# Kernel tuning notes

Measured on AMD Instinct MI355X. Metric: run time of the kernel, lower is better.

## Reference

```python
"""One hybrid decoder layer (Hymba-style parallel head groups) with DeepNorm post-normalisation.

Input  x: (BATCH, SEQ, D_MODEL) float32 residual stream.
Output  : (BATCH, SEQ, D_MODEL).

Per layer:
  proj = x @ W_in  (one combined projection; columns split among head groups)
    group A (8 heads): differential attention, partial rotary (first quarter of each sub-head dims)
    group B (8 heads): MoBA block-sparse attention (blocks of 256, top-3 past blocks + own causal block,
                       selected blocks gathered), partial rotary (first quarter of head dims)
  mix = concat(A, B) @ W_out
  x = LayerNorm(alpha * x + mix)
  ffn = W_down( silu(causal_dwconv3(x W_gate)) * (x W_val) )
  x = LayerNorm(alpha * x + ffn)
"""
import math
import jax, jax.numpy as jnp
from jax import lax
import numpy as np

D_MODEL = 2048
BATCH = 4
SEQ = 4096
DEPTH = 1

HEAD_DIM = 128
N_HEADS_TOTAL = D_MODEL // HEAD_DIM
N_DIFF_HEADS = N_HEADS_TOTAL // 2
N_MOBA_HEADS = N_HEADS_TOTAL - N_DIFF_HEADS
DIFF_SUB = HEAD_DIM // 2
DIFF_W = N_DIFF_HEADS * HEAD_DIM
MOBA_W = N_MOBA_HEADS * HEAD_DIM
MIX_W = DIFF_W + MOBA_W
IN_COLS = 3 * DIFF_W + 3 * MOBA_W
ROPE_THETA = 500000.0
ROT_FRACTION = 4
MOBA_BLOCK = 256
MOBA_TOPK = 3
MOBA_Q_CHUNK = 32
DIFF_Q_CHUNK = 128
FFN_DIM = 5632
CONV_W = 3
LN_EPS = 1e-5
RMS_EPS = 1e-5
DEEPNORM_ALPHA = (2.0 * DEPTH) ** 0.25
DEEPNORM_BETA = (8.0 * DEPTH) ** -0.25
DIFF_SCALE = DIFF_SUB ** -0.5
MOBA_SCALE = HEAD_DIM ** -0.5


def rope_tables(seq, rot_dim):
    inv = 1.0 / (ROPE_THETA ** (jnp.arange(0, rot_dim, 2, dtype=jnp.float32) / rot_dim))
    pos = jnp.arange(seq, dtype=jnp.float32)
    ang = pos[:, None] * inv[None, :]
    return jnp.cos(ang), jnp.sin(ang)


def apply_partial_rope(x, cos, sin):
    half = cos.shape[-1]
    rot = 2 * half
    x1, x2, xp = x[..., :half], x[..., half:rot], x[..., rot:]
    c = cos.astype(x.dtype)
    s = sin.astype(x.dtype)
    return jnp.concatenate([x1 * c - x2 * s, x2 * c + x1 * s, xp], axis=-1)


def layer_norm(x, g, b):
    xf = x.astype(jnp.float32)
    mu = jnp.mean(xf, axis=-1, keepdims=True)
    var = jnp.mean(jnp.square(xf - mu), axis=-1, keepdims=True)
    y = (xf - mu) * lax.rsqrt(var + LN_EPS)
    return (y * g.astype(jnp.float32) + b.astype(jnp.float32)).astype(x.dtype)


def diff_attention(q, k, v, lam, lam_init, subln_g, cos, sin):
    B, S = q.shape[0], q.shape[1]
    H = N_DIFF_HEADS
    q = q.reshape(B, S, H, 2, DIFF_SUB).transpose(0, 2, 3, 1, 4)
    k = k.reshape(B, S, H, 2, DIFF_SUB).transpose(0, 2, 3, 1, 4)
    v = v.reshape(B, S, H, HEAD_DIM).transpose(0, 2, 1, 3)
    q = apply_partial_rope(q, cos, sin)
    k = apply_partial_rope(k, cos, sin)
    C = DIFF_Q_CHUNK
    nq = S // C
    q_blocks = jnp.moveaxis(q.reshape(B, H, 2, nq, C, DIFF_SUB), 3, 0)
    kpos = jnp.arange(S)

    def one_block(args):
        q_blk, i = args
        s = jnp.einsum('bhjcd,bhjkd->bhjck', q_blk, k,
                       preferred_element_type=jnp.float32) * DIFF_SCALE
        qpos = i * C + jnp.arange(C)
        s = jnp.where(kpos[None, :] <= qpos[:, None], s, -jnp.inf)
        p = jax.nn.softmax(s, axis=-1)
        a = p[:, :, 0] - lam * p[:, :, 1]
        return jnp.einsum('bhck,bhkd->bhcd', a.astype(v.dtype), v)

    o = lax.map(one_block, (q_blocks, jnp.arange(nq)))
    o = jnp.moveaxis(o, 0, 2).reshape(B, H, S, HEAD_DIM)
    of = o.astype(jnp.float32)
    of = of * lax.rsqrt(jnp.mean(jnp.square(of), axis=-1, keepdims=True) + RMS_EPS)
    of = of * subln_g.astype(jnp.float32) * (1.0 - lam_init)
    return of.astype(v.dtype).transpose(0, 2, 1, 3).reshape(B, S, DIFF_W)


def moba_attention(q, k, v, cos, sin):
    B, S = q.shape[0], q.shape[1]
    H = N_MOBA_HEADS
    q = q.reshape(B, S, H, HEAD_DIM).transpose(0, 2, 1, 3)
    k = k.reshape(B, S, H, HEAD_DIM).transpose(0, 2, 1, 3)
    v = v.reshape(B, S, H, HEAD_DIM).transpose(0, 2, 1, 3)
    q = apply_partial_rope(q, cos, sin)
    k = apply_partial_rope(k, cos, sin)
    NB = -(-S // MOBA_BLOCK)
    S_pad = NB * MOBA_BLOCK
    K_SEL = min(MOBA_TOPK, NB)
    pad = ((0, 0), (0, 0), (0, S_pad - S), (0, 0))
    k_pad = jnp.pad(k, pad)
    v_pad = jnp.pad(v, pad)
    kb = k_pad.reshape(B, H, NB, MOBA_BLOCK, HEAD_DIM)
    vb = v_pad.reshape(B, H, NB, MOBA_BLOCK, HEAD_DIM)
    counts = jnp.minimum(MOBA_BLOCK, S - jnp.arange(NB) * MOBA_BLOCK).astype(jnp.float32)
    kmean = jnp.sum(kb.astype(jnp.float32), axis=3) / counts[None, None, :, None]
    gate = jnp.einsum('bhsd,bhnd->bhsn', q.astype(jnp.float32), kmean)
    qblk = jnp.arange(S) // MOBA_BLOCK
    past = jnp.arange(NB)[None, :] < qblk[:, None]
    gate = jnp.where(past, gate, -jnp.inf)
    top_val, top_idx = lax.top_k(gate, K_SEL)
    top_valid = jnp.isfinite(top_val)

    C = MOBA_Q_CHUNK
    nc = S // C
    q_c = jnp.moveaxis(q.reshape(B, H, nc, C, HEAD_DIM), 2, 0)
    idx_c = jnp.moveaxis(top_idx.reshape(B, H, nc, C, K_SEL), 2, 0)
    val_c = jnp.moveaxis(top_valid.reshape(B, H, nc, C, K_SEL), 2, 0)
    bi = jnp.arange(B)[:, None, None, None]
    hi = jnp.arange(H)[None, :, None, None]

    def one_chunk(args):
        qc, ic, vc, i = args
        start = i * C
        blk_start = (start // MOBA_BLOCK) * MOBA_BLOCK
        k_own = lax.dynamic_slice_in_dim(k_pad, blk_start, MOBA_BLOCK, axis=2)
        v_own = lax.dynamic_slice_in_dim(v_pad, blk_start, MOBA_BLOCK, axis=2)
        qpos = start + jnp.arange(C)
        kpos = blk_start + jnp.arange(MOBA_BLOCK)
        s_own = jnp.einsum('bhcd,bhkd->bhck', qc, k_own,
                           preferred_element_type=jnp.float32) * MOBA_SCALE
        s_own = jnp.where(kpos[None, :] <= qpos[:, None], s_own, -jnp.inf)
        k_sel = kb[bi, hi, ic]
        v_sel = vb[bi, hi, ic]
        s_sel = jnp.einsum('bhcd,bhcjkd->bhcjk', qc, k_sel,
                           preferred_element_type=jnp.float32) * MOBA_SCALE
        s_sel = jnp.where(vc[..., None], s_sel, -jnp.inf)
        s_sel = s_sel.reshape(B, H, C, K_SEL * MOBA_BLOCK)
        p = jax.nn.softmax(jnp.concatenate([s_own, s_sel], axis=-1), axis=-1)
        p_own = p[..., :MOBA_BLOCK].astype(v.dtype)
        p_sel = p[..., MOBA_BLOCK:].reshape(B, H, C, K_SEL, MOBA_BLOCK).astype(v.dtype)
        return (jnp.einsum('bhck,bhkd->bhcd', p_own, v_own)
                + jnp.einsum('bhcjk,bhcjkd->bhcd', p_sel, v_sel))

    o = lax.map(one_chunk, (q_c, idx_c, val_c, jnp.arange(nc)))
    o = jnp.moveaxis(o, 0, 2).reshape(B, H, S, HEAD_DIM)
    return o.transpose(0, 2, 1, 3).reshape(B, S, MOBA_W)


def conv_ffn(h, w_up, conv_w, conv_b, w_down):
    u = h @ w_up
    g, val = u[..., :FFN_DIM], u[..., FFN_DIM:]
    S = h.shape[1]
    gp = jnp.pad(g, ((0, 0), (CONV_W - 1, 0), (0, 0)))
    gc = conv_b + sum(conv_w[j] * gp[:, j:j + S] for j in range(CONV_W))
    return (jax.nn.silu(gc) * val) @ w_down


def setup_inputs(seed: int = 0) -> dict:
    key = jax.random.key(seed)
    ks = jax.random.split(key, 16)
    f32 = jnp.float32
    x = jax.random.normal(ks[0], (BATCH, SEQ, D_MODEL), f32)
    w_in = jax.random.normal(ks[1], (DEPTH, D_MODEL, IN_COLS), f32) * D_MODEL ** -0.5
    col_scale = np.ones((IN_COLS,), np.float32)
    col_scale[2 * DIFF_W:3 * DIFF_W] = DEEPNORM_BETA
    col_scale[3 * DIFF_W + 2 * MOBA_W:] = DEEPNORM_BETA
    w_in = w_in * jnp.asarray(col_scale)
    lambda_q1 = jax.random.normal(ks[2], (DEPTH, DIFF_SUB), f32) * 0.1
    lambda_k1 = jax.random.normal(ks[3], (DEPTH, DIFF_SUB), f32) * 0.1
    lambda_q2 = jax.random.normal(ks[4], (DEPTH, DIFF_SUB), f32) * 0.1
    lambda_k2 = jax.random.normal(ks[5], (DEPTH, DIFF_SUB), f32) * 0.1
    subln_g = 1.0 + 0.02 * jax.random.normal(ks[6], (DEPTH, HEAD_DIM), f32)
    w_out = jax.random.normal(ks[7], (DEPTH, MIX_W, D_MODEL), f32) * (MIX_W ** -0.5 * DEEPNORM_BETA)
    ln1_g = 1.0 + 0.02 * jax.random.normal(ks[8], (DEPTH, D_MODEL), f32)
    ln1_b = 0.02 * jax.random.normal(ks[9], (DEPTH, D_MODEL), f32)
    w_up = jax.random.normal(ks[10], (DEPTH, D_MODEL, 2 * FFN_DIM), f32) * (D_MODEL ** -0.5 * DEEPNORM_BETA)
    conv_w = jax.random.normal(ks[11], (DEPTH, CONV_W, FFN_DIM), f32) * CONV_W ** -0.5
    conv_b = 0.02 * jax.random.normal(ks[12], (DEPTH, FFN_DIM), f32)
    w_down = jax.random.normal(ks[13], (DEPTH, FFN_DIM, D_MODEL), f32) * (FFN_DIM ** -0.5 * DEEPNORM_BETA)
    ln2_g = 1.0 + 0.02 * jax.random.normal(ks[14], (DEPTH, D_MODEL), f32)
    ln2_b = 0.02 * jax.random.normal(ks[15], (DEPTH, D_MODEL), f32)
    return {"x": x, "w_in": w_in, "lambda_q1": lambda_q1, "lambda_k1": lambda_k1,
            "lambda_q2": lambda_q2, "lambda_k2": lambda_k2, "subln_g": subln_g,
            "w_out": w_out, "ln1_g": ln1_g, "ln1_b": ln1_b, "w_up": w_up,
            "conv_w": conv_w, "conv_b": conv_b, "w_down": w_down,
            "ln2_g": ln2_g, "ln2_b": ln2_b}


def reference(x, w_in, lambda_q1, lambda_k1, lambda_q2, lambda_k2, subln_g, w_out,
              ln1_g, ln1_b, w_up, conv_w, conv_b, w_down, ln2_g, ln2_b):
    S = x.shape[1]
    cos_d, sin_d = rope_tables(S, DIFF_SUB // ROT_FRACTION)
    cos_m, sin_m = rope_tables(S, HEAD_DIM // ROT_FRACTION)
    h = x
    for l in range(DEPTH):
        lam_init = 0.8 - 0.6 * math.exp(-0.3 * l)
        lam = (jnp.exp(jnp.sum(lambda_q1[l].astype(jnp.float32) * lambda_k1[l].astype(jnp.float32)))
               - jnp.exp(jnp.sum(lambda_q2[l].astype(jnp.float32) * lambda_k2[l].astype(jnp.float32)))
               + lam_init)
        proj = h @ w_in[l]
        o0 = 0
        q_d = proj[..., o0:o0 + DIFF_W]; o0 += DIFF_W
        k_d = proj[..., o0:o0 + DIFF_W]; o0 += DIFF_W
        v_d = proj[..., o0:o0 + DIFF_W]; o0 += DIFF_W
        q_m = proj[..., o0:o0 + MOBA_W]; o0 += MOBA_W
        k_m = proj[..., o0:o0 + MOBA_W]; o0 += MOBA_W
        v_m = proj[..., o0:o0 + MOBA_W]
        a_out = diff_attention(q_d, k_d, v_d, lam, lam_init, subln_g[l], cos_d, sin_d)
        b_out = moba_attention(q_m, k_m, v_m, cos_m, sin_m)
        mix = jnp.concatenate([a_out, b_out], axis=-1) @ w_out[l]
        h = layer_norm(DEEPNORM_ALPHA * h + mix, ln1_g[l], ln1_b[l])
        f = conv_ffn(h, w_up[l], conv_w[l], conv_b[l], w_down[l])
        h = layer_norm(DEEPNORM_ALPHA * h + f, ln2_g[l], ln2_b[l])
    return h
```

## Files before the change

kernel.hip:

```cpp
#include <hip/hip_runtime.h>
#include <hip/hip_cooperative_groups.h>
#include <cstdio>
#include <cstdint>
#include <cmath>
namespace cg = cooperative_groups;
#ifndef MK_N_LAUNCHES
#define MK_N_LAUNCHES 1
#endif
namespace pg8 {
#define PG8_LAS __attribute__((address_space(3)))
typedef unsigned short bf16_t;
typedef short bf16x8 __attribute__((ext_vector_type(8)));
typedef float f32x4 __attribute__((ext_vector_type(4)));
typedef unsigned u32x4 __attribute__((ext_vector_type(4)));
constexpr int BM = 256, BK = 64, HALF = 128, HTB = HALF * BK * 2  , STAGE_BYTES = 8 * HTB, NXCD = 8, WGM = 8;

__host__ __device__ __forceinline__ int lds_byte(int r, int c) { const int st = (r >> 4) * 2 + (c >> 5), rr = r & 15, cc = c & 31, ob = rr * 64 + cc * 2; return st * 1024 + (ob ^ (((ob >> 9) & 1) << 5)); }
__host__ __device__ __forceinline__ void stage_rc(int b, int& R, int& C) { const int st = b / 1024, sb = b % 1024, swz = sb ^ (((sb >> 9) & 1) << 5); R = (st >> 1) * 16 + swz / 64; C = (st & 1) * 32 + (swz % 64) / 2; }
__host__ __device__ __forceinline__ int perm32(int rho) { const int n = rho >> 4, i = rho & 15; return 8 * (i >> 2) + 4 * n + (i & 3); }

struct Unit { int pm, pn; };
struct Gemm { const bf16_t* A; const bf16_t* Bt; int M, N, K, lda; };

struct StaticOrder {
// ... 54 lines not shown
                bf16_t* rowp = O + (size_t)r * 6144 + col0;
#pragma unroll
                for (int bj = 0; bj < 2; ++bj) {
                    f32x4 v0 = acc[ai][bj][m][0], v1 = acc[ai][bj][m][1];
                    if (ropeD) {
                        f32x4 p0, p1;
#pragma unroll
                        for (int e = 0; e < 4; ++e) { p0[e] = __shfl_xor(v0[e], 16); p1[e] = __shfl_xor(v1[e], 16); }
                        const f32x4 sg0 = (fq == 0) ? -s0 : s0, sg1 = (fq == 0) ? -s1 : s1;
                        const f32x4 n0 = v0 * c0 + p0 * sg0, n1 = v1 * c1 + p1 * sg1;
                        if (fq < 2) { v0 = n0; v1 = n1; }
                    } else if (ropeM) {
                        f32x4 p0, p1;
#pragma unroll
                        for (int e = 0; e < 4; ++e) { p0[e] = __shfl_xor(v0[e], 32); p1[e] = __shfl_xor(v1[e], 32); }
                        const f32x4 sg0 = (fq < 2) ? -s0 : s0, sg1 = (fq < 2) ? -s1 : s1;
                        v0 = v0 * c0 + p0 * sg0; v1 = v1 * c1 + p1 * sg1;
                    }
                    v0 = v0 * sc; v1 = v1 * sc;
                    ks[bj][0] += v0; ks[bj][1] += v1;
                    u32x4 w; w.x = pk_bf16(v0[0], v0[1]); w.y = pk_bf16(v0[2], v0[3]); w.z = pk_bf16(v1[0], v1[1]); w.w = pk_bf16(v1[2], v1[3]);
                    *(u32x4*)(rowp + bj * HALF) = w;
                }
            }
        if (region == 4) {
#pragma unroll
            for (int bj = 0; bj < 2; ++bj)
#pragma unroll
                for (int n = 0; n < 2; ++n)
#pragma unroll
                    for (int e = 0; e < 4; ++e) { float v = ks[bj][n][e]; v += __shfl_xor(v, 1); v += __shfl_xor(v, 2); v += __shfl_xor(v, 4); v += __shfl_xor(v, 8); ks[bj][n][e] = v; }
            if (fr == 0) {
                float* kp = kpart + (size_t)(u.pm * 2 + wr) * 1024 + (col0 - 4096);
#pragma unroll
                for (int bj = 0; bj < 2; ++bj) { *(f32x4*)(kp + bj * HALF) = ks[bj][0]; *(f32x4*)(kp + bj * HALF + 4) = ks[bj][1]; }
            }
        }
    }
};

struct EpiResid {
    static constexpr bool PERM = false, AFTER_DRAIN = false;
    const float* base; float* out; int ldc; float alpha;
    __device__ __forceinline__ void operator()(const f32x4 (&acc)[2][2][4][2], const Unit& u, int wr, int wc, int fr, int fq) const {
        const int col0 = u.pn * BM + wc * 32 + 4 * fq;
#pragma unroll
        for (int ai = 0; ai < 2; ++ai)
#pragma unroll
            for (int m = 0; m < 4; ++m) { const size_t off = (size_t)(u.pm * BM + ai * HALF + wr * 64 + m * 16 + fr) * ldc + col0;
#pragma unroll
                for (int bj = 0; bj < 2; ++bj)
#pragma unroll
                    for (int n = 0; n < 2; ++n) { const f32x4 bs = *(const f32x4*)(base + off + bj * HALF + n * 16); *(f32x4*)(out + off + bj * HALF + n * 16) = bs * alpha + acc[ai][bj][m][n]; } }
    }
};

template <class Epi, class Sched, bool ALIGN_EPI = false, bool SP2 = false>
__device__ __forceinline__ void gemm_phase(PG8_LAS unsigned char* lds, const Gemm g, const Sched& S, const Epi& E) {
    const int tid = threadIdx.x, wid = __builtin_amdgcn_readfirstlane(tid >> 6), lane = tid & 63, wr = wid >> 2, wc = wid & 3, fr = lane & 15, fq = lane >> 4;
    const int K = g.K, nt = K / BK;
    unsigned voffA[2], voffB[2];
#pragma unroll
    for (int i = 0; i < 2; ++i) { int R, C; stage_rc(tid * 16 + i * 8192, R, C); const int Rb = Epi::PERM ? ((R & ~31) + perm32(R & 31)) : R;
        voffA[i] = (unsigned)(R * g.lda + C) * 2u; voffB[i] = (unsigned)(Rb * K + C) * 2u; }
    const size_t kstep = (size_t)(BK * 2);
    const size_t hstepB = (size_t)HALF * K * 2, hstepA = (size_t)HALF * g.lda * 2;
    const size_t tstepB = 2 * hstepB, tstepA = 2 * hstepA;
    const unsigned ldsw = (unsigned)wid * 1024u;
    const int aoff = lds_byte(wr * 64 + fr, fq * 8), boff = lds_byte(wc * 32 + fr, fq * 8);
#define PG8_SA(b, h) (((b) * 2 + (h)) * HTB)
#define PG8_SB(b, h) ((4 + (b) * 2 + (h)) * HTB)
#define PG8_STAGE(bufoff, gbase, voff) do { _Pragma("unroll") for (int _i = 0; _i < 2; ++_i) \
        __builtin_amdgcn_global_load_lds((const unsigned*)((const char*)(gbase) + (voff)[_i]), (PG8_LAS unsigned*)(lds + (bufoff) + ldsw + _i * 8192), 16, 0, 0); } while (0)
#define PG8_LDA(dst, b, h) do { _Pragma("unroll") for (int m = 0; m < 4; ++m) _Pragma("unroll") for (int k = 0; k < 2; ++k) dst[m][k] = *(const PG8_LAS bf16x8*)(lds + PG8_SA(b, h) + aoff + m * 2048 + k * 1024); } while (0)
#define PG8_LDB(dst, b, h) do { _Pragma("unroll") for (int n = 0; n < 2; ++n) _Pragma("unroll") for (int k = 0; k < 2; ++k) dst[n][k] = *(const PG8_LAS bf16x8*)(lds + PG8_SB(b, h) + boff + n * 2048 + k * 1024); } while (0)
#define PG8_MMA(ai, bj, At, Bt) do { __builtin_amdgcn_s_setprio(1); _Pragma("unroll") for (int m = 0; m < 4; ++m) _Pragma("unroll") for (int n = 0; n < 2; ++n) _Pragma("unroll") for (int k = 0; k < 2; ++k) \
        acc[ai][bj][m][n] = __builtin_amdgcn_mfma_f32_16x16x32_bf16(Bt[n][k], At[m][k], acc[ai][bj][m][n], 0, 0, 0); __builtin_amdgcn_s_setprio(0); } while (0)
#define PG8_WAIT_V(n) asm volatile("s_waitcnt vmcnt(" #n ")" ::: "memory")
#define PG8_WAIT_L(n) asm volatile("s_waitcnt lgkmcnt(" #n ")" ::: "memory")
#define PG8_BAR __builtin_amdgcn_s_barrier()
#define PG8_SCHED __builtin_amdgcn_sched_barrier(0)
    Unit cur, nxt; int ui = 0;
    if (!S.next(0, cur)) return;
    f32x4 acc[2][2][4][2];
#pragma unroll
    for (int a = 0; a < 2; ++a)
#pragma unroll
        for (int b = 0; b < 2; ++b)
#pragma unroll
            for (int m = 0; m < 4; ++m)
#pragma unroll
                for (int n = 0; n < 2; ++n) acc[a][b][m][n] = (f32x4){0.f, 0.f, 0.f, 0.f};
    bf16x8 At[4][2], B0[2][2], B1[2][2];
    const char* cA = (const char*)g.A + (size_t)cur.pm * tstepA; const char* cB = (const char*)g.Bt + (size_t)cur.pn * tstepB;
    S.a_ready(cur);
    if constexpr (SP2) {
        PG8_STAGE(PG8_SB(0, 0), cB, voffB); PG8_STAGE(PG8_SB(0, 1), cB + hstepB, voffB); PG8_STAGE(PG8_SA(0, 0), cA, voffA); PG8_STAGE(PG8_SA(0, 1), cA + hstepA, voffA);
        if (wr == 1) PG8_BAR;
        PG8_WAIT_V(2); PG8_BAR;
        PG8_STAGE(PG8_SB(1, 0), cB + kstep, voffB); PG8_STAGE(PG8_SA(1, 0), cA + kstep, voffA); PG8_STAGE(PG8_SB(1, 1), cB + hstepB + kstep, voffB);
        PG8_WAIT_V(6); PG8_BAR;
    } else {
        PG8_STAGE(PG8_SB(0, 0), cB, voffB); PG8_STAGE(PG8_SA(0, 0), cA, voffA); PG8_STAGE(PG8_SB(0, 1), cB + hstepB, voffB); PG8_STAGE(PG8_SA(0, 1), cA + hstepA, voffA);
        if (wr == 1) PG8_BAR;
        PG8_WAIT_V(4); PG8_BAR;
        PG8_STAGE(PG8_SB(1, 0), cB + kstep, voffB); PG8_STAGE(PG8_SA(1, 0), cA + kstep, voffA); PG8_STAGE(PG8_SB(1, 1), cB + hstepB + kstep, voffB);
// ... 231 lines not shown
#pragma unroll
      for (int s = 0; s < 8; ++s) qf[s] = *(const bf16x8*)(qp + 16 * s); }
    const bf16_t* Kg = P + rowbase * PITCH + 4096 + h * 128; const bf16_t* Vg = P + rowbase * PITCH + 5120 + h * 128;
    LAS float* km = (LAS float*)(lds + OFF_KM);
    for (int idx = tid; idx < blk * 128; idx += 512) { const int n = idx >> 7, d = idx & 127; const float* kp = kpart + (size_t)((b * 16 + n) * 2) * 1024 + h * 128 + d; km[idx] = kp[0] + kp[1024]; }
    TileRegs R;
    tile_load(R, Kg + (size_t)(256 * blk) * PITCH, Vg + (size_t)(256 * blk) * PITCH, tid); tile_store(R, lds + OFF_K, lds + OFF_V, tid);
    __syncthreads();
    unsigned selmask = 0u;
    {
        float tv0 = -INFINITY, tv1 = -INFINITY, tv2 = -INFINITY; int ti0 = -1, ti1 = -1, ti2 = -1;
        for (int n = 0; n < blk; ++n) {
            float part = 0.f;
#pragma unroll
            for (int s = 0; s < 8; ++s) { const LAS float* kp = km + n * 128 + 16 * s + 8 * hi; const f32x4 ka = *(const LAS f32x4*)kp, kc = *(const LAS f32x4*)(kp + 4);
                part += bf2f(qf[s][0]) * ka[0] + bf2f(qf[s][1]) * ka[1] + bf2f(qf[s][2]) * ka[2] + bf2f(qf[s][3]) * ka[3] + bf2f(qf[s][4]) * kc[0] + bf2f(qf[s][5]) * kc[1] + bf2f(qf[s][6]) * kc[2] + bf2f(qf[s][7]) * kc[3]; }
            const float tot = xsum32(part);
            if (tot > tv0) { tv2 = tv1; ti2 = ti1; tv1 = tv0; ti1 = ti0; tv0 = tot; ti0 = n; }
            else if (tot > tv1) { tv2 = tv1; ti2 = ti1; tv1 = tot; ti1 = n; }
            else if (tot > tv2) { tv2 = tot; ti2 = n; }
        }
        if (ti0 >= 0) selmask |= 1u << ti0; if (ti1 >= 0) selmask |= 1u << ti1; if (ti2 >= 0) selmask |= 1u << ti2;
    }
    f32x16 o[4];
#pragma unroll
    for (int d = 0; d < 4; ++d)
#pragma unroll
        for (int r = 0; r < 16; ++r) o[d][r] = 0.f;
    float m = NEG, l = 0.f;
    const int NT = 4 + 4 * blk;
    for (int t = 0; t < NT; ++t) {
        const int cur = t & 1;
        if (t + 1 < NT) { const int t1 = t + 1; const int key0n = (t1 < 4) ? 256 * blk + 64 * t1 : 64 * (t1 - 4); tile_load(R, Kg + (size_t)key0n * PITCH, Vg + (size_t)key0n * PITCH, tid); }
        bool doit, causal, sel; int qd;
        if (t < 4) { const int kr = 64 * t, qr0 = 32 * wid; doit = kr <= qr0 + 31; causal = kr + 63 > qr0; qd = qr0 + l32 - kr; sel = true; }
        else { const int n = (t - 4) >> 2; sel = (selmask >> n) & 1u; doit = __any(sel); causal = false; qd = 0; }
        if (doit) tile_compute<8>(o, m, l, qf, lds + OFF_K + cur * 16384, lds + OFF_V + cur * 16384, 0, lane, causal, qd, sel);
        if (t + 1 < NT) tile_store(R, lds + OFF_K + (cur ^ 1) * 16384, lds + OFF_V + (cur ^ 1) * 16384, tid);
        __syncthreads();
    }
    const float inv = 1.0f / xsum32(l);
    bf16_t* op = AO + (rowbase + q0 + l32) * AOP + 1024 + h * 128 + 4 * hi;
#pragma unroll
    for (int d = 0; d < 4; ++d)
#pragma unroll
        for (int g = 0; g < 4; ++g) { u32x2 w; w.x = pg8::pk_bf16(o[d][4 * g] * inv, o[d][4 * g + 1] * inv); w.y = pg8::pk_bf16(o[d][4 * g + 2] * inv, o[d][4 * g + 3] * inv); *(u32x2*)(op + 32 * d + 8 * g) = w; }
}
}
#define LAS __attribute__((address_space(3)))
typedef unsigned short bf16;
typedef unsigned v4u __attribute__((ext_vector_type(4)));
typedef unsigned v2u __attribute__((ext_vector_type(2)));
typedef float f32x4 __attribute__((ext_vector_type(4)));
#ifndef SKIPMASK
#define SKIPMASK 0
#endif
constexpr int NWAVES = 8;
constexpr int N_LAUNCHES = MK_N_LAUNCHES;
constexpr int NPH = 9;
constexpr int SEQ = 4096, NB = 4, M = NB * SEQ, D = 2048, NPROJ = 6144, FF = 5632, NUP = 2 * FF;
constexpr float LN_EPS = 1e-5f;
constexpr float ALPHA = 1.189207115002721f;
constexpr float LOG2E = 1.4426950408889634f;
constexpr size_t MiB = 1u << 20;
constexpr size_t WS_CTL = 0;
constexpr size_t WS_TABD = 1 * MiB, WS_TABM = WS_TABD + 4096 * 16 * 4;
constexpr size_t WS_KPART = 2 * MiB;
constexpr size_t WS_WUP = 4 * MiB, WS_WDOWN = 48 * MiB, WS_WIN = 72 * MiB, WS_WOUT = 96 * MiB;
constexpr size_t WS_XB = 104 * MiB, WS_P = 168 * MiB, WS_AO = 360 * MiB;
constexpr size_t WS_U = 96 * MiB;
constexpr size_t WS_H1B = 448 * MiB, WS_END = 512 * MiB;
static_assert(WS_U + (size_t)M * NUP * 2 <= WS_H1B && WS_AO + (size_t)M * D * 2 <= WS_H1B && WS_WIN + (size_t)NPROJ * D * 2 <= WS_WOUT && WS_WDOWN + (size_t)D * FF * 2 <= WS_WIN, "ws map");
constexpr int LDS_BYTES = 147456;
constexpr int LDS_MISC = 131072;

struct Args { const float* in[16]; float* out; unsigned char* ws; float invD[8]; float invM[16]; int ph_lo, ph_hi; };

__device__ __forceinline__ float wave_sum(float v) {
#pragma unroll
    for (int o = 1; o < 64; o <<= 1) v += __shfl_xor(v, o);
    return v;
}
__device__ __forceinline__ void p0_transpose_item(const float* W, int K, int N, bf16* WT, LAS float* scr, int item, int lane) {
    const int nblk = N / 32, kb = item / nblk, nb = item % nblk, k0 = 64 * kb, n0 = 32 * nb;
#pragma unroll 8
    for (int i = 0; i < 32; ++i) { const int kk = 2 * i + (lane >> 5); scr[kk * 33 + (lane & 31)] = W[(size_t)(k0 + kk) * N + n0 + (lane & 31)]; }
    asm volatile("s_waitcnt lgkmcnt(0)" ::: "memory");
    const int c = lane & 7;
#pragma unroll
    for (int j = 0; j < 4; ++j) { const int n = (lane >> 3) + 8 * j; const LAS float* s = scr + (8 * c) * 33 + n;
        v4u o; o.x = pg8::pk_bf16(s[0 * 33], s[1 * 33]); o.y = pg8::pk_bf16(s[2 * 33], s[3 * 33]); o.z = pg8::pk_bf16(s[4 * 33], s[5 * 33]); o.w = pg8::pk_bf16(s[6 * 33], s[7 * 33]);
        *(v4u*)(WT + (size_t)(n0 + n) * K + k0 + 8 * c) = o; }
    asm volatile("s_waitcnt lgkmcnt(0)" ::: "memory");
}
__device__ __forceinline__ void ln_rows(float* io, bf16* ob, const float* g, const float* bta, int gw, int NGW, int lane) {
    for (int m = gw; m < M; m += NGW) {
        f32x4* xr = (f32x4*)(io + (size_t)m * D) + lane;
        f32x4 v[8]; float s = 0.f;
#pragma unroll
        for (int j = 0; j < 8; ++j) { v[j] = xr[64 * j]; s += (v[j].x + v[j].y) + (v[j].z + v[j].w); }
        const float mean = wave_sum(s) * (1.f / D); float s2 = 0.f;
#pragma unroll
        for (int j = 0; j < 8; ++j) { v[j] = v[j] - mean; s2 += (v[j].x * v[j].x + v[j].y * v[j].y) + (v[j].z * v[j].z + v[j].w * v[j].w); }
        const float rstd = rsqrtf(wave_sum(s2) * (1.f / D) + LN_EPS);
#pragma unroll
        for (int j = 0; j < 8; ++j) { const f32x4 gg = *((const f32x4*)g + lane + 64 * j), bb = *((const f32x4*)bta + lane + 64 * j);
            const f32x4 y = v[j] * rstd * gg + bb; xr[64 * j] = y;
            if (ob) { v2u w; w.x = pg8::pk_bf16(y.x, y.y); w.y = pg8::pk_bf16(y.z, y.w); *((v2u*)(ob + (size_t)m * D) + lane + 64 * j) = w; } }
    }
}

__global__ void __launch_bounds__(NWAVES * 64, 2) mega(Args args) {
    extern __shared__ __attribute__((aligned(16))) unsigned char lds_raw[];
    LAS unsigned char* lds = (LAS unsigned char*)lds_raw;
    cg::grid_group grid = cg::this_grid();
    const int G = gridDim.x, bx = blockIdx.x;
#define TIDS() int tid = threadIdx.x; asm volatile("" : "+v"(tid)); const int lane = tid & 63, wave = __builtin_amdgcn_readfirstlane(tid >> 6); const int gw = bx * NWAVES + wave, NGW = G * NWAVES; (void)lane; (void)gw; (void)NGW
    const int lo = args.ph_lo, hi = args.ph_hi;
#define IN(k) (lo <= (k) && (k) < hi)
#define SEAM(k) do { if (IN(k) && IN((k) + 1)) grid.sync(); } while (0)

    if (IN(0) && !(SKIPMASK & (1 << 0))) { TIDS();
        const float* x = args.in[0]; const float* w_in = args.in[1]; const float* w_out = args.in[7]; const float* w_up = args.in[10]; const float* w_down = args.in[13]; unsigned char* ws = args.ws; unsigned* ctl = (unsigned*)(ws + WS_CTL); float* tabD = (float*)(ws + WS_TABD); float* tabM = (float*)(ws + WS_TABM); bf16* Wt_in = (bf16*)(ws + WS_WIN); bf16* Wt_out = (bf16*)(ws + WS_WOUT); bf16* Wt_up = (bf16*)(ws + WS_WUP); bf16* Wt_down = (bf16*)(ws + WS_WDOWN); bf16* XB = (bf16*)(ws + WS_XB);

        if (bx == 0 && tid == 0) ctl[0] = 0u;
        LAS float* scr = (LAS float*)(lds + wave * 16384);
        constexpr int I_IN = (D / 64) * (NPROJ / 32), I_OUT = (D / 64) * (D / 32), I_UP = (D / 64) * (NUP / 32), I_DN = (FF / 64) * (D / 32);
        constexpr int NITEMS = I_IN + I_OUT + I_UP + I_DN;
        for (int it = gw; it < NITEMS; it += NGW) {
            int r = it;
            if (r < I_IN) { p0_transpose_item(w_in, D, NPROJ, Wt_in, scr, r, lane); continue; } r -= I_IN;
            if (r < I_OUT) { p0_transpose_item(w_out, D, D, Wt_out, scr, r, lane); continue; } r -= I_OUT;
            if (r < I_UP) { p0_transpose_item(w_up, D, NUP, Wt_up, scr, r, lane); continue; } r -= I_UP;
            p0_transpose_item(w_down, FF, D, Wt_down, scr, r, lane);
        }
        const int gt = bx * (NWAVES * 64) + tid, NGT = G * NWAVES * 64;
        for (size_t i = gt; i < (size_t)M * D / 8; i += NGT) { const f32x4 a = ((const f32x4*)x)[2 * i], b = ((const f32x4*)x)[2 * i + 1];
            v4u o; o.x = pg8::pk_bf16(a.x, a.y); o.y = pg8::pk_bf16(a.z, a.w); o.z = pg8::pk_bf16(b.x, b.y); o.w = pg8::pk_bf16(b.z, b.w); ((v4u*)XB)[i] = o; }
        for (int i = gt; i < SEQ * 24; i += NGT) { const int pos = i / 24, k = i % 24;
            if (k < 8) { const float ang = (float)pos * args.invD[k]; tabD[pos * 16 + k] = cosf(ang); tabD[pos * 16 + 8 + k] = sinf(ang); }
            else { const int kk = k - 8; const float ang = (float)pos * args.invM[kk]; tabM[pos * 32 + kk] = cosf(ang); tabM[pos * 32 + 16 + kk] = sinf(ang); } }
    }
    SEAM(0);
    if (IN(1) && !(SKIPMASK & (1 << 1))) { TIDS();
        unsigned char* ws = args.ws; float* tabD = (float*)(ws + WS_TABD); float* tabM = (float*)(ws + WS_TABM); float* kpart = (float*)(ws + WS_KPART); bf16* Wt_in = (bf16*)(ws + WS_WIN); bf16* XB = (bf16*)(ws + WS_XB); bf16* P = (bf16*)(ws + WS_P);

        pg8::Gemm g{XB, Wt_in, M, NPROJ, D, D}; pg8::StaticOrder S; S.init(M, NPROJ, G, bx);
        pg8::EpiProj E{P, tabD, tabM, kpart, 0.125f * LOG2E, 0.08838834764831845f * LOG2E};
        pg8::gemm_phase<pg8::EpiProj, pg8::StaticOrder, true, true>(lds, g, S, E);
    }
    SEAM(1);
    if (IN(2) && !(SKIPMASK & (1 << 2))) { TIDS();
        const float* lq1 = args.in[2]; const float* lk1 = args.in[3]; const float* lq2 = args.in[4]; const float* lk2 = args.in[5]; const float* subln_g = args.in[6]; unsigned char* ws = args.ws; unsigned* ctl = (unsigned*)(ws + WS_CTL); float* kpart = (float*)(ws + WS_KPART); bf16* P = (bf16*)(ws + WS_P); bf16* AO = (bf16*)(ws + WS_AO);

        float lam;
        { const float a = wave_sum(lq1[lane] * lk1[lane]), b = wave_sum(lq2[lane] * lk2[lane]); lam = expf(a) - expf(b) + 0.2f; }
        volatile LAS int* slot = (volatile LAS int*)(lds + att::OFF_SLOT);
        for (;;) {
            __syncthreads();
            if (tid == 0) *slot = (int)atomicAdd(ctl, 1u);
            __syncthreads();
            const int idx = *slot;
            if (idx >= 1536) break;
            const int gq = 15 - idx / 96, rem = idx % 96, type = rem >> 5, bh = rem & 31, b = bh >> 3, h = bh & 7;
            if (type == 0) {
#ifndef NO_MOBA
 att::moba_unit(b, h, gq, P, AO, kpart, lds, tid);
#endif
 }
            else
#ifndef NO_DIFF
 att::diff_unit(b, h, type == 1 ? 2 * gq + 1 : 2 * gq, P, AO, lam, subln_g, lds, tid);
#else
 ;
#endif
        }
    }
    SEAM(2);
    if (IN(3) && !(SKIPMASK & (1 << 3))) { TIDS();
        const float* x = args.in[0]; float* out = args.out; unsigned char* ws = args.ws; bf16* AO = (bf16*)(ws + WS_AO); bf16* Wt_out = (bf16*)(ws + WS_WOUT);

        pg8::Gemm g{AO, Wt_out, M, D, D, D}; pg8::StaticOrder S; S.init(M, D, G, bx);
        pg8::EpiResid E{x, out, D, ALPHA};
        pg8::gemm_phase<pg8::EpiResid, pg8::StaticOrder, true, true>(lds, g, S, E);
    }
    SEAM(3);
    if (IN(4) && !(SKIPMASK & (1 << 4))) { TIDS(); const float* ln1_g = args.in[8]; const float* ln1_b = args.in[9]; float* out = args.out; unsigned char* ws = args.ws; bf16* H1B = (bf16*)(ws + WS_H1B); ln_rows(out, H1B, ln1_g, ln1_b, gw, NGW, lane); }
    SEAM(4);
    if (IN(5) && !(SKIPMASK & (1 << 5))) { TIDS();
        unsigned char* ws = args.ws; bf16* H1B = (bf16*)(ws + WS_H1B); bf16* Wt_up = (bf16*)(ws + WS_WUP); bf16* U = (bf16*)(ws + WS_U);

        pg8::Gemm g{H1B, Wt_up, M, NUP, D, D}; pg8::StaticOrder S; S.init(M, NUP, G, bx);
        pg8::EpiPlainBf16 E{U, NUP};
        pg8::gemm_phase<pg8::EpiPlainBf16, pg8::StaticOrder, true, true>(lds, g, S, E);
    }
    SEAM(5);
    if (IN(6) && !(SKIPMASK & (1 << 6))) { TIDS();
        const float* conv_w = args.in[11]; const float* conv_b = args.in[12]; unsigned char* ws = args.ws; bf16* U = (bf16*)(ws + WS_U);

        const int gt = bx * (NWAVES * 64) + tid, NGT = G * NWAVES * 64;
        constexpr int NFC = FF / 8, NRC = M / 16;
        for (int it = gt; it < NFC * NRC; it += NGT) {
            const int fc = it % NFC, rc = it / NFC, f0 = 8 * fc, t0 = 16 * rc;
            float w0[8], w1[8], w2[8], cb[8], gm2[8], gm1[8];
#pragma unroll
            for (int e = 0; e < 8; ++e) { w0[e] = conv_w[f0 + e]; w1[e] = conv_w[FF + f0 + e]; w2[e] = conv_w[2 * FF + f0 + e]; cb[e] = conv_b[f0 + e]; gm2[e] = 0.f; gm1[e] = 0.f; }
            if ((t0 & (SEQ - 1)) != 0) {
                const v4u a = *(const v4u*)(U + (size_t)(t0 - 2) * NUP + f0), b = *(const v4u*)(U + (size_t)(t0 - 1) * NUP + f0);
#pragma unroll
                for (int e = 0; e < 4; ++e) { gm2[2 * e] = __uint_as_float(a[e] << 16); gm2[2 * e + 1] = __uint_as_float(a[e] & 0xffff0000u); gm1[2 * e] = __uint_as_float(b[e] << 16); gm1[2 * e + 1] = __uint_as_float(b[e] & 0xffff0000u); }
            }
            for (int r = 0; r < 16; ++r) {
                bf16* up = U + (size_t)(t0 + r) * NUP + f0;
                const v4u gv = *(const v4u*)up, vv = *(const v4u*)(up + FF);
                float gc[8], av[8];
#pragma unroll
                for (int e = 0; e < 4; ++e) { gc[2 * e] = __uint_as_float(gv[e] << 16); gc[2 * e + 1] = __uint_as_float(gv[e] & 0xffff0000u); av[2 * e] = __uint_as_float(vv[e] << 16); av[2 * e + 1] = __uint_as_float(vv[e] & 0xffff0000u); }
#pragma unroll
                for (int e = 0; e < 8; ++e) { const float c = cb[e] + w0[e] * gm2[e] + w1[e] * gm1[e] + w2[e] * gc[e]; gm2[e] = gm1[e]; gm1[e] = gc[e];
                    av[e] = av[e] * c / (1.f + __expf(-c)); }
                v4u o; o.x = pg8::pk_bf16(av[0], av[1]); o.y = pg8::pk_bf16(av[2], av[3]); o.z = pg8::pk_bf16(av[4], av[5]); o.w = pg8::pk_bf16(av[6], av[7]);
                *(v4u*)(up + FF) = o;
            }
        }
    }
    SEAM(6);
    if (IN(7) && !(SKIPMASK & (1 << 7))) { TIDS();
        float* out = args.out; unsigned char* ws = args.ws; bf16* U = (bf16*)(ws + WS_U); bf16* Wt_down = (bf16*)(ws + WS_WDOWN);

        pg8::Gemm g{U + FF, Wt_down, M, D, FF, NUP}; pg8::StaticOrder S; S.init(M, D, G, bx);
        pg8::EpiResid E{out, out, D, ALPHA};
        pg8::gemm_phase<pg8::EpiResid, pg8::StaticOrder, true, true>(lds, g, S, E);
    }
    SEAM(7);
    if (IN(8) && !(SKIPMASK & (1 << 8))) { TIDS(); const float* ln2_g = args.in[14]; const float* ln2_b = args.in[15]; float* out = args.out; ln_rows(out, nullptr, ln2_g, ln2_b, gw, NGW, lane); }
#undef IN
#undef SEAM
}

extern "C" void kernel_launch(void* const* d_in, const int* in_sizes, int n_in, void* d_out, int out_size, void* d_ws, size_t ws_size, hipStream_t stream) {
    static int grid = 0;
    if (grid == 0) {
        if (n_in != 16 || in_sizes[0] != M * D || out_size != M * D || ws_size < WS_END) { fprintf(stderr, "kernel_launch: unexpected shapes (n_in %d, in0 %d, out %d, ws %zu); nothing launched\n", n_in, n_in > 0 ? in_sizes[0] : -1, out_size, ws_size); grid = -1; return; }
        int dev = 0, cus = 0, per_cu = 0;
        if (hipGetDevice(&dev) != hipSuccess || hipDeviceGetAttribute(&cus, hipDeviceAttributeMultiprocessorCount, dev) != hipSuccess) { grid = -1; return; }
        if (hipFuncSetAttribute((const void*)mega, hipFuncAttributeMaxDynamicSharedMemorySize, LDS_BYTES) != hipSuccess) { fprintf(stderr, "kernel_launch: hipFuncSetAttribute failed\n"); grid = -1; return; }
        if (hipOccupancyMaxActiveBlocksPerMultiprocessor(&per_cu, (const void*)mega, NWAVES * 64, LDS_BYTES) != hipSuccess || per_cu < 1) { fprintf(stderr, "kernel_launch: occupancy query failed (%d)\n", per_cu); (void)hipGetLastError(); per_cu = 1; }
        grid = cus * per_cu;
    }
    if (grid < 0) return;
    Args a{};
    for (int i = 0; i < 16; ++i) a.in[i] = (const float*)d_in[i];
    a.out = (float*)d_out; a.ws = (unsigned char*)d_ws;
    for (int i = 0; i < 8; ++i) a.invD[i] = (float)(1.0 / pow(500000.0, (double)(2 * i) / 16.0));
    for (int i = 0; i < 16; ++i) a.invM[i] = (float)(1.0 / pow(500000.0, (double)(2 * i) / 32.0));
    if (N_LAUNCHES == 1) {
        a.ph_lo = 0; a.ph_hi = NPH;
        void* kargs[] = {&a};
        hipError_t e = hipLaunchCooperativeKernel((const void*)mega, dim3(grid), dim3(NWAVES * 64), kargs, LDS_BYTES, stream);
        if (e != hipSuccess) fprintf(stderr, "cooperative launch failed: %s (grid %d)\n", hipGetErrorString(e), grid);
    } else {
        for (int ph = 0; ph < NPH; ++ph) { a.ph_lo = ph; a.ph_hi = ph + 1; hipLaunchKernelGGL(mega, dim3(grid), dim3(NWAVES * 64), LDS_BYTES, stream, a); }
    }
}
```

Baseline: 2.452 ms.

## Fuse causal depthwise conv and SiLU gating into up-projection GEMM epilogue

The up-projection weight rows are interleaved so each 256-wide output tile holds matching gate and value columns. The GEMM epilogue then applies the causal 3-tap conv (using lane shuffles and LDS boundary rows), SiLU and the gating, and writes only the bf16 activation. This removes the separate conv phase and the round trip through the full 2*FF intermediate. Rows at tile boundaries are fixed up before the down-projection from saved fp32 gate rows, which adds extra synchronisation and a more complex epilogue. An ATT_REPS benchmarking loop is also added, defaulting to one pass.

Result: faster. 2.317 ms (-5.5%).

```diff
diff --git a/kernel.hip b/kernel.hip
--- a/kernel.hip
+++ b/kernel.hip
@@ -130,6 +130,55 @@
                 for (int bj = 0; bj < 2; ++bj)
 #pragma unroll
                     for (int n = 0; n < 2; ++n) { const f32x4 bs = *(const f32x4*)(base + off + bj * HALF + n * 16); *(f32x4*)(out + off + bj * HALF + n * 16) = bs * alpha + acc[ai][bj][m][n]; } }
+    }
+};
+
+typedef unsigned u32x2 __attribute__((ext_vector_type(2)));
+struct EpiConvGate {
+    static constexpr bool PERM = true, AFTER_DRAIN = false;
+    bf16_t* ACT; const float* conv_w; const float* conv_b; float* HG; float* FX; PG8_LAS float* bnd;
+    __device__ __forceinline__ void operator()(const f32x4 (&acc)[2][2][4][2], const Unit& u, int wr, int wc, int fr, int fq) const {
+        constexpr int F = 5632;
+        const int lane = fr + 16 * fq;
+        const int cl = wc * 32 + 8 * fq;
+        const int f0 = u.pn * 128 + cl;
+        if (fr >= 14) {
+#pragma unroll
+            for (int ai = 0; ai < 2; ++ai) { PG8_LAS float* bp = bnd + ((2 * ai + wr) * 2 + (fr - 14)) * 128 + cl;
+                *(PG8_LAS f32x4*)bp = acc[ai][0][3][0]; *(PG8_LAS f32x4*)(bp + 4) = acc[ai][0][3][1]; }
+            if (wr == 1) { float* hp = HG + ((size_t)u.pm * 2 + (fr - 14)) * F + f0; *(f32x4*)hp = acc[1][0][3][0]; *(f32x4*)(hp + 4) = acc[1][0][3][1]; }
+        }
+        asm volatile("s_waitcnt lgkmcnt(0)\n\ts_barrier" ::: "memory");
+        const int s1 = (lane & 48) | ((fr - 1) & 15), s2 = (lane & 48) | ((fr - 2) & 15);
+        const bool seq_start = (u.pm & 15) == 0;
+#pragma unroll
+        for (int n = 0; n < 2; ++n) {
+            const f32x4 w0 = *(const f32x4*)(conv_w + f0 + 4 * n), w1 = *(const f32x4*)(conv_w + F + f0 + 4 * n), w2 = *(const f32x4*)(conv_w + 2 * F + f0 + 4 * n), cb = *(const f32x4*)(conv_b + f0 + 4 * n);
+#pragma unroll
+            for (int ai = 0; ai < 2; ++ai) {
+                __builtin_amdgcn_sched_barrier(0);
+                const int ci = 2 * ai + wr;
+                f32x4 bm1 = {0.f, 0.f, 0.f, 0.f}, bm2 = bm1;
+                if (ci > 0) { const PG8_LAS float* bp = bnd + ((ci - 1) * 2) * 128 + cl + 4 * n; bm2 = *(const PG8_LAS f32x4*)bp; bm1 = *(const PG8_LAS f32x4*)(bp + 128); }
+                f32x4 pa = bm1, pb = (fr == 0) ? bm2 : bm1;
+#pragma unroll
+                for (int m = 0; m < 4; ++m) {
+                    const f32x4 g = acc[ai][0][m][n], vv = acc[ai][1][m][n];
+                    f32x4 A, B;
+#pragma unroll
+                    for (int e = 0; e < 4; ++e) { A[e] = __shfl(g[e], s1); B[e] = __shfl(g[e], s2); }
+                    const f32x4 p1 = (fr == 0) ? pa : A, p2 = (fr < 2) ? pb : B;
+                    pa = A; pb = B;
+                    const f32x4 gc = cb + w0 * p2 + w1 * p1 + w2 * g;
+                    if (ai == 0 && m == 0 && wr == 0 && fr < 2 && !seq_start) { float* fp = FX + (((size_t)u.pm * 2 + fr) * 2) * F + f0 + 4 * n; *(f32x4*)fp = gc; *(f32x4*)(fp + F) = vv; }
+                    f32x4 a;
+#pragma unroll
+                    for (int e = 0; e < 4; ++e) a[e] = vv[e] * gc[e] * __builtin_amdgcn_rcpf(1.f + __builtin_amdgcn_exp2f(-1.4426950408889634f * gc[e]));
+                    u32x2 w; w.x = pk_bf16(a[0], a[1]); w.y = pk_bf16(a[2], a[3]);
+                    *(u32x2*)(ACT + (size_t)(u.pm * BM + ai * HALF + wr * 64 + m * 16 + fr) * F + f0 + 4 * n) = w;
+                }
+            }
+        }
     }
 };
 
@@ -467,6 +516,9 @@
 typedef unsigned v4u __attribute__((ext_vector_type(4)));
 typedef unsigned v2u __attribute__((ext_vector_type(2)));
 typedef float f32x4 __attribute__((ext_vector_type(4)));
+#ifndef ATT_REPS
+#define ATT_REPS 1
+#endif
 #ifndef SKIPMASK
 #define SKIPMASK 0
 #endif
@@ -483,9 +535,10 @@
 constexpr size_t WS_KPART = 2 * MiB;
 constexpr size_t WS_WUP = 4 * MiB, WS_WDOWN = 48 * MiB, WS_WIN = 72 * MiB, WS_WOUT = 96 * MiB;
 constexpr size_t WS_XB = 104 * MiB, WS_P = 168 * MiB, WS_AO = 360 * MiB;
-constexpr size_t WS_U = 96 * MiB;
+constexpr size_t WS_ACT = 168 * MiB;
+constexpr size_t WS_HG = 424 * MiB, WS_FX = 428 * MiB;
 constexpr size_t WS_H1B = 448 * MiB, WS_END = 512 * MiB;
-static_assert(WS_U + (size_t)M * NUP * 2 <= WS_H1B && WS_AO + (size_t)M * D * 2 <= WS_H1B && WS_WIN + (size_t)NPROJ * D * 2 <= WS_WOUT && WS_WDOWN + (size_t)D * FF * 2 <= WS_WIN, "ws map");
+static_assert(WS_ACT + (size_t)M * FF * 2 <= WS_AO && WS_FX + (size_t)64 * 4 * FF * 4 <= WS_H1B && WS_AO + (size_t)M * D * 2 <= WS_H1B && WS_WIN + (size_t)NPROJ * D * 2 <= WS_WOUT && WS_WDOWN + (size_t)D * FF * 2 <= WS_WIN, "ws map");
 constexpr int LDS_BYTES = 147456;
 constexpr int LDS_MISC = 131072;
 
@@ -496,8 +549,9 @@
     for (int o = 1; o < 64; o <<= 1) v += __shfl_xor(v, o);
     return v;
 }
-__device__ __forceinline__ void p0_transpose_item(const float* W, int K, int N, bf16* WT, LAS float* scr, int item, int lane) {
+template <int UPMAP> __device__ __forceinline__ void p0_transpose_item(const float* W, int K, int N, bf16* WT, LAS float* scr, int item, int lane) {
     const int nblk = N / 32, kb = item / nblk, nb = item % nblk, k0 = 64 * kb, n0 = 32 * nb;
+    const int r0 = UPMAP ? ((n0 < 5632) ? 256 * (n0 >> 7) + (n0 & 127) : 256 * ((n0 - 5632) >> 7) + 128 + ((n0 - 5632) & 127)) : n0;
 #pragma unroll 8
     for (int i = 0; i < 32; ++i) { const int kk = 2 * i + (lane >> 5); scr[kk * 33 + (lane & 31)] = W[(size_t)(k0 + kk) * N + n0 + (lane & 31)]; }
     asm volatile("s_waitcnt lgkmcnt(0)" ::: "memory");
@@ -505,7 +559,7 @@
 #pragma unroll
     for (int j = 0; j < 4; ++j) { const int n = (lane >> 3) + 8 * j; const LAS float* s = scr + (8 * c) * 33 + n;
         v4u o; o.x = pg8::pk_bf16(s[0 * 33], s[1 * 33]); o.y = pg8::pk_bf16(s[2 * 33], s[3 * 33]); o.z = pg8::pk_bf16(s[4 * 33], s[5 * 33]); o.w = pg8::pk_bf16(s[6 * 33], s[7 * 33]);
-        *(v4u*)(WT + (size_t)(n0 + n) * K + k0 + 8 * c) = o; }
+        *(v4u*)(WT + (size_t)(r0 + n) * K + k0 + 8 * c) = o; }
     asm volatile("s_waitcnt lgkmcnt(0)" ::: "memory");
 }
 __device__ __forceinline__ void ln_rows(float* io, bf16* ob, const float* g, const float* bta, int gw, int NGW, int lane) {
@@ -538,16 +592,16 @@
     if (IN(0) && !(SKIPMASK & (1 << 0))) { TIDS();
         const float* x = args.in[0]; const float* w_in = args.in[1]; const float* w_out = args.in[7]; const float* w_up = args.in[10]; const float* w_down = args.in[13]; unsigned char* ws = args.ws; unsigned* ctl = (unsigned*)(ws + WS_CTL); float* tabD = (float*)(ws + WS_TABD); float* tabM = (float*)(ws + WS_TABM); bf16* Wt_in = (bf16*)(ws + WS_WIN); bf16* Wt_out = (bf16*)(ws + WS_WOUT); bf16* Wt_up = (bf16*)(ws + WS_WUP); bf16* Wt_down = (bf16*)(ws + WS_WDOWN); bf16* XB = (bf16*)(ws + WS_XB);
 
-        if (bx == 0 && tid == 0) ctl[0] = 0u;
+        if (bx == 0 && tid == 0) { ctl[0] = 0u; ctl[64] = 0u; }
         LAS float* scr = (LAS float*)(lds + wave * 16384);
         constexpr int I_IN = (D / 64) * (NPROJ / 32), I_OUT = (D / 64) * (D / 32), I_UP = (D / 64) * (NUP / 32), I_DN = (FF / 64) * (D / 32);
         constexpr int NITEMS = I_IN + I_OUT + I_UP + I_DN;
         for (int it = gw; it < NITEMS; it += NGW) {
             int r = it;
-            if (r < I_IN) { p0_transpose_item(w_in, D, NPROJ, Wt_in, scr, r, lane); continue; } r -= I_IN;
-            if (r < I_OUT) { p0_transpose_item(w_out, D, D, Wt_out, scr, r, lane); continue; } r -= I_OUT;
-            if (r < I_UP) { p0_transpose_item(w_up, D, NUP, Wt_up, scr, r, lane); continue; } r -= I_UP;
-            p0_transpose_item(w_down, FF, D, Wt_down, scr, r, lane);
+            if (r < I_IN) { p0_transpose_item<0>(w_in, D, NPROJ, Wt_in, scr, r, lane); continue; } r -= I_IN;
+            if (r < I_OUT) { p0_transpose_item<0>(w_out, D, D, Wt_out, scr, r, lane); continue; } r -= I_OUT;
+            if (r < I_UP) { p0_transpose_item<1>(w_up, D, NUP, Wt_up, scr, r, lane); continue; } r -= I_UP;
+            p0_transpose_item<0>(w_down, FF, D, Wt_down, scr, r, lane);
         }
         const int gt = bx * (NWAVES * 64) + tid, NGT = G * NWAVES * 64;
         for (size_t i = gt; i < (size_t)M * D / 8; i += NGT) { const f32x4 a = ((const f32x4*)x)[2 * i], b = ((const f32x4*)x)[2 * i + 1];
@@ -571,9 +625,10 @@
         float lam;
         { const float a = wave_sum(lq1[lane] * lk1[lane]), b = wave_sum(lq2[lane] * lk2[lane]); lam = expf(a) - expf(b) + 0.2f; }
         volatile LAS int* slot = (volatile LAS int*)(lds + att::OFF_SLOT);
+        for (int rep = 0; rep < ATT_REPS; ++rep)
         for (;;) {
             __syncthreads();
-            if (tid == 0) *slot = (int)atomicAdd(ctl, 1u);
+            if (tid == 0) *slot = (int)atomicAdd(ctl + 64 * rep, 1u);
             __syncthreads();
             const int idx = *slot;
             if (idx >= 1536) break;
@@ -603,47 +658,30 @@
     if (IN(4) && !(SKIPMASK & (1 << 4))) { TIDS(); const float* ln1_g = args.in[8]; const float* ln1_b = args.in[9]; float* out = args.out; unsigned char* ws = args.ws; bf16* H1B = (bf16*)(ws + WS_H1B); ln_rows(out, H1B, ln1_g, ln1_b, gw, NGW, lane); }
     SEAM(4);
     if (IN(5) && !(SKIPMASK & (1 << 5))) { TIDS();
-        unsigned char* ws = args.ws; bf16* H1B = (bf16*)(ws + WS_H1B); bf16* Wt_up = (bf16*)(ws + WS_WUP); bf16* U = (bf16*)(ws + WS_U);
-
-        pg8::Gemm g{H1B, Wt_up, M, NUP, D, D}; pg8::StaticOrder S; S.init(M, NUP, G, bx);
-        pg8::EpiPlainBf16 E{U, NUP};
-        pg8::gemm_phase<pg8::EpiPlainBf16, pg8::StaticOrder, true, true>(lds, g, S, E);
+        const float* conv_w = args.in[11]; const float* conv_b = args.in[12]; unsigned char* ws = args.ws;
+        pg8::Gemm g{(bf16*)(ws + WS_H1B), (bf16*)(ws + WS_WUP), M, NUP, D, D}; pg8::StaticOrder S; S.init(M, NUP, G, bx);
+        pg8::EpiConvGate E{(bf16*)(ws + WS_ACT), conv_w, conv_b, (float*)(ws + WS_HG), (float*)(ws + WS_FX), (LAS float*)(lds + LDS_MISC)};
+        pg8::gemm_phase<pg8::EpiConvGate, pg8::StaticOrder, true, true>(lds, g, S, E);
     }
     SEAM(5);
-    if (IN(6) && !(SKIPMASK & (1 << 6))) { TIDS();
-        const float* conv_w = args.in[11]; const float* conv_b = args.in[12]; unsigned char* ws = args.ws; bf16* U = (bf16*)(ws + WS_U);
-
-        const int gt = bx * (NWAVES * 64) + tid, NGT = G * NWAVES * 64;
-        constexpr int NFC = FF / 8, NRC = M / 16;
-        for (int it = gt; it < NFC * NRC; it += NGT) {
-            const int fc = it % NFC, rc = it / NFC, f0 = 8 * fc, t0 = 16 * rc;
-            float w0[8], w1[8], w2[8], cb[8], gm2[8], gm1[8];
-#pragma unroll
-            for (int e = 0; e < 8; ++e) { w0[e] = conv_w[f0 + e]; w1[e] = conv_w[FF + f0 + e]; w2[e] = conv_w[2 * FF + f0 + e]; cb[e] = conv_b[f0 + e]; gm2[e] = 0.f; gm1[e] = 0.f; }
-            if ((t0 & (SEQ - 1)) != 0) {
-                const v4u a = *(const v4u*)(U + (size_t)(t0 - 2) * NUP + f0), b = *(const v4u*)(U + (size_t)(t0 - 1) * NUP + f0);
-#pragma unroll
-                for (int e = 0; e < 4; ++e) { gm2[2 * e] = __uint_as_float(a[e] << 16); gm2[2 * e + 1] = __uint_as_float(a[e] & 0xffff0000u); gm1[2 * e] = __uint_as_float(b[e] << 16); gm1[2 * e + 1] = __uint_as_float(b[e] & 0xffff0000u); }
-            }
-            for (int r = 0; r < 16; ++r) {
-                bf16* up = U + (size_t)(t0 + r) * NUP + f0;
-                const v4u gv = *(const v4u*)up, vv = *(const v4u*)(up + FF);
-                float gc[8], av[8];
-#pragma unroll
-                for (int e = 0; e < 4; ++e) { gc[2 * e] = __uint_as_float(gv[e] << 16); gc[2 * e + 1] = __uint_as_float(gv[e] & 0xffff0000u); av[2 * e] = __uint_as_float(vv[e] << 16); av[2 * e + 1] = __uint_as_float(vv[e] & 0xffff0000u); }
-#pragma unroll
-                for (int e = 0; e < 8; ++e) { const float c = cb[e] + w0[e] * gm2[e] + w1[e] * gm1[e] + w2[e] * gc[e]; gm2[e] = gm1[e]; gm1[e] = gc[e];
-                    av[e] = av[e] * c / (1.f + __expf(-c)); }
-                v4u o; o.x = pg8::pk_bf16(av[0], av[1]); o.y = pg8::pk_bf16(av[2], av[3]); o.z = pg8::pk_bf16(av[4], av[5]); o.w = pg8::pk_bf16(av[6], av[7]);
-                *(v4u*)(up + FF) = o;
-            }
-        }
-    }
-    SEAM(6);
     if (IN(7) && !(SKIPMASK & (1 << 7))) { TIDS();
-        float* out = args.out; unsigned char* ws = args.ws; bf16* U = (bf16*)(ws + WS_U); bf16* Wt_down = (bf16*)(ws + WS_WDOWN);
-
-        pg8::Gemm g{U + FF, Wt_down, M, D, FF, NUP}; pg8::StaticOrder S; S.init(M, D, G, bx);
+        const float* conv_w = args.in[11]; float* out = args.out; unsigned char* ws = args.ws;
+        bf16* ACT = (bf16*)(ws + WS_ACT); const float* HG = (const float*)(ws + WS_HG); const float* FX = (const float*)(ws + WS_FX);
+        pg8::StaticOrder S; S.init(M, D, G, bx);
+        { pg8::Unit u; int last = -1;
+          for (int i = 0; S.next(i, u); ++i) { const int pm = u.pm; if ((pm & 15) == 0 || pm == last) continue; last = pm;
+            for (int idx = tid; idx < 2 * (FF / 4); idx += NWAVES * 64) { const int r = idx / (FF / 4), f = 4 * (idx % (FF / 4));
+                const f32x4 gp = *(const f32x4*)(FX + (((size_t)pm * 2 + r) * 2) * FF + f), vv = *(const f32x4*)(FX + (((size_t)pm * 2 + r) * 2 + 1) * FF + f);
+                const f32x4 h1 = *(const f32x4*)(HG + ((size_t)(pm - 1) * 2 + 1) * FF + f), h2 = *(const f32x4*)(HG + ((size_t)(pm - 1) * 2) * FF + f);
+                const f32x4 w0 = *(const f32x4*)(conv_w + f), w1 = *(const f32x4*)(conv_w + FF + f);
+                const f32x4 gc = (r == 0) ? gp + w1 * h1 + w0 * h2 : gp + w0 * h1;
+                f32x4 a;
+#pragma unroll
+                for (int e = 0; e < 4; ++e) a[e] = vv[e] * gc[e] * __builtin_amdgcn_rcpf(1.f + __builtin_amdgcn_exp2f(-1.4426950408889634f * gc[e]));
+                v2u w; w.x = pg8::pk_bf16(a[0], a[1]); w.y = pg8::pk_bf16(a[2], a[3]);
+                *(v2u*)(ACT + (size_t)(pm * 256 + r) * FF + f) = w; } }
+          __threadfence(); __syncthreads(); }
+        pg8::Gemm g{ACT, (bf16*)(ws + WS_WDOWN), M, D, FF, FF};
         pg8::EpiResid E{out, out, D, ALPHA};
         pg8::gemm_phase<pg8::EpiResid, pg8::StaticOrder, true, true>(lds, g, S, E);
     }
```
